# Kernel optimization log

Measured on AMD Instinct MI355X. Metric: run time of the kernel, lower is better.

The kernel has to match this reference:

```python
"""Hybrid decoder trunk with parallel head groups (Hymba-style) mixing a causal
Conformer convolution module and stick-breaking attention.

Inputs:
  x : (BATCH, SEQ, D_MODEL) float32 residual stream
  p : (DEPTH, BATCH, SEQ, PLE_DIM) float32 per-layer input embeddings
  plus stacked per-layer parameters (leading axis DEPTH) and a final norm gain.
Output:
  (BATCH, SEQ, D_MODEL) float32

Per layer i:
  hn = RMSNorm(h)
  u  = hn @ W_in[i]  -> columns split into
       attention group: q, k, v, gate   (ATTN_DIM each, N_HEADS x HEAD_DIM)
       conv group     : glu_value, glu_gate, gate (CONV_DIM each)
  attention: stick-breaking, strictly causal, no positional encoding,
       swept in 128-query blocks; per-head RMSNorm; * silu(gate)
  conv: GLU -> causal depthwise conv (width 31) -> LayerNorm over channels ->
       swish -> pointwise projection; RMSNorm; * silu(gate)
  h = h + concat(attn, conv) @ W_out[i]
  h = h + (p[i] @ W_ple[i]) * sigmoid(RMSNorm(h) @ W_ple_gate[i])
Final RMSNorm.
"""
import jax, jax.numpy as jnp
from jax import lax
import numpy as np

D_MODEL = 1024
BATCH = 8
SEQ = 2048
DEPTH = 2

D_MIX = D_MODEL
ATTN_DIM = D_MIX // 2
CONV_DIM = D_MIX - ATTN_DIM
HEAD_DIM = 64
N_HEADS = ATTN_DIM // HEAD_DIM
CONV_WIDTH = 31
Q_BLOCK = 128
PLE_DIM = 256
D_IN = 4 * ATTN_DIM + 3 * CONV_DIM
EPS = 1e-6


def rms_norm(x, g):
    xf = x.astype(jnp.float32)
    y = xf * lax.rsqrt(jnp.mean(xf * xf, axis=-1, keepdims=True) + EPS)
    return (y * g.astype(jnp.float32)).astype(x.dtype)


def layer_norm(x, g, b):
    xf = x.astype(jnp.float32)
    mu = jnp.mean(xf, axis=-1, keepdims=True)
    xc = xf - mu
    y = xc * lax.rsqrt(jnp.mean(xc * xc, axis=-1, keepdims=True) + EPS)
    return (y * g.astype(jnp.float32) + b.astype(jnp.float32)).astype(x.dtype)


def stick_breaking_attention(q, k, v):
    """q, k, v: (B, S, H, Dh). Strictly causal stick-breaking attention.
    A[t,s] = sigmoid(z_ts) * prod_{s<j<t} (1 - sigmoid(z_tj)), s < t, computed in
    log space with a reverse cumulative sum of log(1 - beta) terms."""
    S = q.shape[1]
    scale = HEAD_DIM ** -0.5
    outs = []
    for blk in range(S // Q_BLOCK):
        q0 = blk * Q_BLOCK
        kend = q0 + Q_BLOCK
        qb = q[:, q0:kend]
        kb = k[:, :kend]
        vb = v[:, :kend]
        z = jnp.einsum('bqhd,bkhd->bhqk', qb, kb).astype(jnp.float32) * scale
        qpos = q0 + jnp.arange(Q_BLOCK)[:, None]
        kpos = jnp.arange(kend)[None, :]
        causal = kpos < qpos
        log_1m_beta = jnp.where(causal, -jax.nn.softplus(z), 0.0)
        suffix = lax.cumsum(log_1m_beta, axis=3, reverse=True) - log_1m_beta
        log_a = jax.nn.log_sigmoid(z) + suffix
        a = jnp.where(causal, jnp.exp(log_a), 0.0)
        outs.append(jnp.einsum('bhqk,bkhd->bqhd', a.astype(v.dtype), vb))
    return jnp.concatenate(outs, axis=1)


def causal_depthwise_conv(x, w, b):
    """x: (B, S, C); w: (CONV_WIDTH, C); b: (C,). Left-padded so out[t] uses x[<=t]."""
    rhs = w[:, None, :].astype(x.dtype)
    y = lax.conv_general_dilated(
        x, rhs, window_strides=(1,), padding=((CONV_WIDTH - 1, 0),),
        dimension_numbers=('NWC', 'WIO', 'NWC'), feature_group_count=x.shape[-1])
    return y + b.astype(x.dtype)


def setup_inputs(seed: int = 0) -> dict:
    key = jax.random.key(seed)
    ks = jax.random.split(key, 16)
    f32 = jnp.float32
    nrm = lambda k, shape, s: jax.random.normal(k, shape, f32) * s
    return {
        "x": nrm(ks[0], (BATCH, SEQ, D_MODEL), 1.0),
        "p": nrm(ks[1], (DEPTH, BATCH, SEQ, PLE_DIM), 1.0),
        "norm_g": 1.0 + nrm(ks[2], (DEPTH, D_MODEL), 0.02),
        "w_in": nrm(ks[3], (DEPTH, D_MODEL, D_IN), D_MODEL ** -0.5),
        "attn_out_g": 1.0 + nrm(ks[4], (DEPTH, HEAD_DIM), 0.02),
        "dw_w": nrm(ks[5], (DEPTH, CONV_WIDTH, CONV_DIM), CONV_WIDTH ** -0.5),
        "dw_b": nrm(ks[6], (DEPTH, CONV_DIM), 0.02),
        "conv_ln_g": 1.0 + nrm(ks[7], (DEPTH, CONV_DIM), 0.02),
        "conv_ln_b": nrm(ks[8], (DEPTH, CONV_DIM), 0.02),
        "w_pw": nrm(ks[9], (DEPTH, CONV_DIM, CONV_DIM), CONV_DIM ** -0.5),
        "conv_out_g": 1.0 + nrm(ks[10], (DEPTH, CONV_DIM), 0.02),
        "w_out": nrm(ks[11], (DEPTH, D_MIX, D_MODEL), D_MIX ** -0.5),
        "ple_norm_g": 1.0 + nrm(ks[12], (DEPTH, D_MODEL), 0.02),
        "w_ple_gate": nrm(ks[13], (DEPTH, D_MODEL, D_MODEL), D_MODEL ** -0.5),
        "w_ple": nrm(ks[14], (DEPTH, PLE_DIM, D_MODEL), PLE_DIM ** -0.5),
        "final_g": 1.0 + nrm(ks[15], (D_MODEL,), 0.02),
    }


def reference(x, p, norm_g, w_in, attn_out_g, dw_w, dw_b, conv_ln_g, conv_ln_b,
              w_pw, conv_out_g, w_out, ple_norm_g, w_ple_gate, w_ple, final_g):
    B, S, _ = x.shape
    split_at = np.cumsum([ATTN_DIM, ATTN_DIM, ATTN_DIM, ATTN_DIM,
                          CONV_DIM, CONV_DIM])
    h = x
    for i in range(DEPTH):
        hn = rms_norm(h, norm_g[i])
        u = hn @ w_in[i]
        q, k, v, g_attn, c_val, c_gate, g_conv = jnp.split(u, split_at, axis=-1)

        heads = lambda t: t.reshape(B, S, N_HEADS, HEAD_DIM)
        o = stick_breaking_attention(heads(q), heads(k), heads(v))
        o = rms_norm(o, attn_out_g[i]).reshape(B, S, ATTN_DIM)
        y_attn = o * jax.nn.silu(g_attn)

        c = c_val * jax.nn.sigmoid(c_gate)
        c = causal_depthwise_conv(c, dw_w[i], dw_b[i])
        c = jax.nn.silu(layer_norm(c, conv_ln_g[i], conv_ln_b[i]))
        c = c @ w_pw[i]
        y_conv = rms_norm(c, conv_out_g[i]) * jax.nn.silu(g_conv)

        y = jnp.concatenate([y_attn, y_conv], axis=-1) @ w_out[i]
        h = h + y

        gate = jax.nn.sigmoid(rms_norm(h, ple_norm_g[i]) @ w_ple_gate[i])
        h = h + (p[i].astype(h.dtype) @ w_ple[i]) * gate
    return rms_norm(h, final_g)
```

## Files before the change

### kernel.hip

```cpp
#include <hip/hip_runtime.h>
#include <hip/hip_cooperative_groups.h>
#include <cstdio>
#include <cstdint>
namespace cg = cooperative_groups;
namespace pg8 {
#define PG8_LAS __attribute__((address_space(3)))
typedef unsigned short bf16_t;
typedef short bf16x8 __attribute__((ext_vector_type(8)));
typedef float f32x4 __attribute__((ext_vector_type(4)));
typedef unsigned u32x4 __attribute__((ext_vector_type(4)));
constexpr int BM = 256, BK = 64, HALF = 128, HTB = HALF * BK * 2  , STAGE_BYTES = 8 * HTB, NXCD = 8, WGM = 8;

__host__ __device__ __forceinline__ int lds_byte(int r, int c) { const int st = (r >> 4) * 2 + (c >> 5), rr = r & 15, cc = c & 31, ob = rr * 64 + cc * 2; return st * 1024 + (ob ^ (((ob >> 9) & 1) << 5)); }
__host__ __device__ __forceinline__ void stage_rc(int b, int& R, int& C) { const int st = b / 1024, sb = b % 1024, swz = sb ^ (((sb >> 9) & 1) << 5); R = (st >> 1) * 16 + swz / 64; C = (st & 1) * 32 + (swz % 64) / 2; }
__host__ __device__ __forceinline__ int perm32(int rho) { const int n = rho >> 4, i = rho & 15; return 8 * (i >> 2) + 4 * n + (i & 3); }

struct Unit { int pm, pn; };
struct Gemm { const bf16_t* A; const bf16_t* Bt; int M, N, K; };

struct StaticOrder {
    int nM, nN, nwg, G, c;
    __host__ __device__ void init(int M, int N, int G_, int c_) { nM = M / BM; nN = N / BM; nwg = nM * nN; G = G_; c = c_; }
    __host__ __device__ bool next(int i, Unit& u) const {
        const long L = (long)i * G + c; if (L >= nwg) return false;
// ... 135 lines not shown
typedef unsigned u32x4 __attribute__((ext_vector_type(4)));
typedef unsigned u32x2 __attribute__((ext_vector_type(2)));
typedef __bf16 bf16x2_t __attribute__((ext_vector_type(2)));

constexpr int NB = 8, SEQ = 2048, DM = 1024, MT = NB * SEQ, DIN = 3584, NH = 8, HD = 64, CWID = 31, PLE = 256, CD = 512;
constexpr float EPS = 1e-6f;
constexpr float QSCALE = 0.125f * 1.4426950408889634f;

constexpr size_t MiB = 1u << 20;
constexpr size_t W_IN = 0, W_PW = 7340032, W_OUT = W_PW + 524288, W_PG = W_OUT + 2097152, W_PLE = W_PG + 2097152, W_LAYER = 12 * MiB;
static_assert(W_PLE + 524288 == W_LAYER, "weight map");
constexpr int UP = 2560, UQ = 0, UK = 512, USGA = 1024, UGLU = 1536, USGC = 2048;
constexpr size_t WS_PB = 24 * MiB, WS_HB = 40 * MiB, WS_Y = 72 * MiB, WS_VT = 104 * MiB, WS_SSA = 120 * MiB, WS_SSB = 121 * MiB, WS_SSC = 122 * MiB, WS_U = 123 * MiB;
constexpr size_t WS_H1B = WS_U  , WS_C2 = 203 * MiB, WS_EB = 219 * MiB, WS_CTL = 252 * MiB, CTL_BYTES = 16384, WS_END = WS_CTL + CTL_BYTES;
static_assert(WS_U + (size_t)MT * UP * 2 <= WS_C2, "ws map");
constexpr int LDS_BYTES = 147456;
constexpr int NPHASE = 12;
#ifndef PROBE_DUP
#define PROBE_DUP 0
#endif

__device__ __forceinline__ unsigned pk2(float lo, float hi) { f32x2 v = {lo, hi}; bf16x2_t b = __builtin_convertvector(v, bf16x2_t); return __builtin_bit_cast(unsigned, b); }
__device__ __forceinline__ float bflo(unsigned u) { return __builtin_bit_cast(float, u << 16); }
__device__ __forceinline__ float bfhi(unsigned u) { return __builtin_bit_cast(float, u & 0xffff0000u); }
__device__ __forceinline__ float fexp2(float x) { return __builtin_amdgcn_exp2f(x); }
__device__ __forceinline__ float flog2(float x) { return __builtin_amdgcn_logf(x); }
__device__ __forceinline__ float frcp(float x) { return __builtin_amdgcn_rcpf(x); }
__device__ __forceinline__ float frsq(float x) { return __builtin_amdgcn_rsqf(x); }
__device__ __forceinline__ float sigmoidf_(float x) { return frcp(1.0f + fexp2(-1.4426950408889634f * x)); }
__device__ __forceinline__ float siluf_(float x) { return x * sigmoidf_(x); }
#define MFMA32(a, b, c) __builtin_amdgcn_mfma_f32_32x32x16_bf16((a), (b), (c), 0, 0, 0)

__device__ __forceinline__ float shx(float v, int m, int lane) { return __builtin_bit_cast(float, __builtin_amdgcn_ds_bpermute((lane ^ m) << 2, __builtin_bit_cast(int, v))); }
__device__ __forceinline__ float wave_sum(float v, int lane) {
#pragma unroll
    for (int o = 1; o < 64; o <<= 1) v += shx(v, o, lane);
    return v;
}
__device__ __forceinline__ float row_rstd(const float* ss, int row, int fq, int lane) {
    const f32x4 p = *(const f32x4*)(ss + (size_t)row * 16 + fq * 4);
    float s = (p[0] + p[1]) + (p[2] + p[3]);
    s += shx(s, 16, lane); s += shx(s, 32, lane);
    return frsq(s * (1.0f / DM) + EPS);
}

struct EpiIn {
    static constexpr bool PERM = true, AFTER_DRAIN = false; static constexpr int MID_T = 0;
    bf16_t* U; bf16_t* VT; const float* ss;
    __device__ __forceinline__ void operator()(const f32x4 (&acc)[2][2][4][2], const pg8::Unit& u, int, int, int, int) const {
        int t_ = threadIdx.x; asm volatile("" : "+v"(t_));
        const int lane = t_ & 63, fr = lane & 15, fq = lane >> 4, wid_ = __builtin_amdgcn_readfirstlane(t_ >> 6), wr = wid_ >> 2, wc = wid_ & 3;
        const int pn = u.pn;
        f32x4 pp[2][4];
#pragma unroll
        for (int ai = 0; ai < 2; ++ai)
#pragma unroll
            for (int m = 0; m < 4; ++m) pp[ai][m] = *(const f32x4*)(ss + (size_t)(u.pm * 256 + ai * 128 + wr * 64 + m * 16 + fr) * 16 + fq * 4);
#pragma unroll
        for (int ai = 0; ai < 2; ++ai)
#pragma unroll
            for (int m = 0; m < 4; ++m) {
                const int row = u.pm * 256 + ai * 128 + wr * 64 + m * 16 + fr;
                float s_ = (pp[ai][m][0] + pp[ai][m][1]) + (pp[ai][m][2] + pp[ai][m][3]);
                s_ += shx(s_, 16, lane); s_ += shx(s_, 32, lane);
                const float rs = frsq(s_ * (1.0f / DM) + EPS);
#pragma unroll
                for (int bj = 0; bj < 2; ++bj) {
                    const int col0 = pn * 256 + bj * 128 + wc * 32 + 8 * fq;
                    f32x4 v0 = acc[ai][bj][m][0] * rs, v1 = acc[ai][bj][m][1] * rs;
                    if (pn < 4) {
                        const float sc = pn < 2 ? QSCALE : 1.0f;
                        v0 = v0 * sc; v1 = v1 * sc;
                        u32x4 w; w[0] = pk2(v0[0], v0[1]); w[1] = pk2(v0[2], v0[3]); w[2] = pk2(v1[0], v1[1]); w[3] = pk2(v1[2], v1[3]);
                        *(u32x4*)(U + (size_t)row * UP + col0) = w;
                    } else if (pn < 6) {
                        const int vc = col0 - 1024, hh = vc >> 6, d0 = vc & 63, b = row >> 11, s = row & 2047;
                        bf16_t* vp = VT + ((size_t)((b * NH + hh) * HD + d0)) * SEQ + s;
                        const unsigned w0 = pk2(v0[0], v0[1]), w1 = pk2(v0[2], v0[3]), w2 = pk2(v1[0], v1[1]), w3 = pk2(v1[2], v1[3]);
                        vp[0 * SEQ] = (bf16_t)(w0 & 0xffffu); vp[1 * SEQ] = (bf16_t)(w0 >> 16);
                        vp[2 * SEQ] = (bf16_t)(w1 & 0xffffu); vp[3 * SEQ] = (bf16_t)(w1 >> 16);
                        vp[4 * SEQ] = (bf16_t)(w2 & 0xffffu); vp[5 * SEQ] = (bf16_t)(w2 >> 16);
                        vp[6 * SEQ] = (bf16_t)(w3 & 0xffffu); vp[7 * SEQ] = (bf16_t)(w3 >> 16);
                    } else if (pn < 8 || pn >= 12) {
                        u32x4 w; w[0] = pk2(siluf_(v0[0]), siluf_(v0[1])); w[1] = pk2(siluf_(v0[2]), siluf_(v0[3]));
                        w[2] = pk2(siluf_(v1[0]), siluf_(v1[1])); w[3] = pk2(siluf_(v1[2]), siluf_(v1[3]));
                        *(u32x4*)(U + (size_t)row * UP + (pn < 8 ? col0 - 512 : col0 - 1024)) = w;
                    } else {
                        const int ch0 = (col0 - 2048) >> 1;
                        u32x2 w; w[0] = pk2(v0[0] * sigmoidf_(v0[1]), v0[2] * sigmoidf_(v0[3])); w[1] = pk2(v1[0] * sigmoidf_(v1[1]), v1[2] * sigmoidf_(v1[3]));
                        *(u32x2*)(U + (size_t)row * UP + UGLU + ch0) = w;
                    }
                }
                asm volatile("" ::: "memory");
            }
    }
};

struct EpiPw {
    static constexpr bool PERM = true, AFTER_DRAIN = false; static constexpr int MID_T = 0;
    const bf16_t* U; bf16_t* Y; const float* cog; float* ssC;
    __device__ __forceinline__ void operator()(const f32x4 (&acc)[2][2][4][2], const pg8::Unit& u, int, int, int, int) const {
        int t_ = threadIdx.x; asm volatile("" : "+v"(t_));
        const int lane = t_ & 63, fr = lane & 15, fq = lane >> 4, wid_ = __builtin_amdgcn_readfirstlane(t_ >> 6), wr = wid_ >> 2, wc = wid_ & 3;
#pragma unroll
        for (int ai = 0; ai < 2; ++ai)
#pragma unroll
            for (int m = 0; m < 4; ++m) {
                const int row = u.pm * 256 + ai * 128 + wr * 64 + m * 16 + fr;
                float sq = 0.f;
#pragma unroll
                for (int bj = 0; bj < 2; ++bj) {
                    const int col0 = u.pn * 256 + bj * 128 + wc * 32 + 8 * fq;
                    const f32x4 v0 = acc[ai][bj][m][0], v1 = acc[ai][bj][m][1];
                    sq += (v0[0] * v0[0] + v0[1] * v0[1]) + (v0[2] * v0[2] + v0[3] * v0[3]) + (v1[0] * v1[0] + v1[1] * v1[1]) + (v1[2] * v1[2] + v1[3] * v1[3]);
                    const f32x4 g0 = *(const f32x4*)(cog + col0), g1 = *(const f32x4*)(cog + col0 + 4);
                    const u32x4 sg = *(const u32x4*)(U + (size_t)row * UP + USGC + col0);
                    u32x4 w;
                    w[0] = pk2(v0[0] * g0[0] * bflo(sg[0]), v0[1] * g0[1] * bfhi(sg[0])); w[1] = pk2(v0[2] * g0[2] * bflo(sg[1]), v0[3] * g0[3] * bfhi(sg[1]));
                    w[2] = pk2(v1[0] * g1[0] * bflo(sg[2]), v1[1] * g1[1] * bfhi(sg[2])); w[3] = pk2(v1[2] * g1[2] * bflo(sg[3]), v1[3] * g1[3] * bfhi(sg[3]));
                    *(u32x4*)(Y + (size_t)row * DM + col0) = w;
                }
                sq += shx(sq, 16, lane); sq += shx(sq, 32, lane);
                if (fq == 0) ssC[(size_t)row * 8 + u.pn * 4 + wc] = sq;
                asm volatile("" ::: "memory");
            }
    }
};

struct EpiE {
    static constexpr bool PERM = true, AFTER_DRAIN = false; static constexpr int MID_T = 0;
    bf16_t* EB;
    __device__ __forceinline__ void operator()(const f32x4 (&acc)[2][2][4][2], const pg8::Unit& u, int, int, int, int) const {
        int t_ = threadIdx.x; asm volatile("" : "+v"(t_));
        const int lane = t_ & 63, fr = lane & 15, fq = lane >> 4, wid_ = __builtin_amdgcn_readfirstlane(t_ >> 6), wr = wid_ >> 2, wc = wid_ & 3;
#pragma unroll
        for (int ai = 0; ai < 2; ++ai)
#pragma unroll
            for (int m = 0; m < 4; ++m) {
                const int row = u.pm * 256 + ai * 128 + wr * 64 + m * 16 + fr;
#pragma unroll
                for (int bj = 0; bj < 2; ++bj) {
                    const int col0 = u.pn * 256 + bj * 128 + wc * 32 + 8 * fq;
                    const f32x4 v0 = acc[ai][bj][m][0], v1 = acc[ai][bj][m][1];
                    u32x4 w; w[0] = pk2(v0[0], v0[1]); w[1] = pk2(v0[2], v0[3]); w[2] = pk2(v1[0], v1[1]); w[3] = pk2(v1[2], v1[3]);
                    *(u32x4*)(EB + (size_t)row * DM + col0) = w;
                }
                asm volatile("" ::: "memory");
            }
    }
};

template <bool BB> struct EpiOut {
    static constexpr bool PERM = true, AFTER_DRAIN = false; static constexpr int MID_T = 8;
    const float* base; const bf16_t* baseb; bf16_t* HB; float* ss; const float* ssC;
    __device__ __forceinline__ void mid(f32x4 (&acc)[2][2][4][2], const pg8::Unit& u) const {
        int t_ = threadIdx.x; asm volatile("" : "+v"(t_));
        const int lane = t_ & 63, fr = lane & 15, fq = lane >> 4, wid_ = __builtin_amdgcn_readfirstlane(t_ >> 6), wr = wid_ >> 2;
        f32x2 pc[2][4];
#pragma unroll
        for (int ai = 0; ai < 2; ++ai)
#pragma unroll
            for (int m = 0; m < 4; ++m) pc[ai][m] = *(const f32x2*)(ssC + (size_t)(u.pm * 256 + ai * 128 + wr * 64 + m * 16 + fr) * 8 + fq * 2);
#pragma unroll
        for (int ai = 0; ai < 2; ++ai)
#pragma unroll
            for (int m = 0; m < 4; ++m) {
                const f32x2 p = pc[ai][m];
                float s = p[0] + p[1];
                s += shx(s, 16, lane); s += shx(s, 32, lane);
                const float rs = frsq(s * (1.0f / CD) + EPS);
#pragma unroll
                for (int bj = 0; bj < 2; ++bj)
#pragma unroll
                    for (int n = 0; n < 2; ++n) acc[ai][bj][m][n] = acc[ai][bj][m][n] * rs;
            }
    }
    __device__ __forceinline__ void operator()(const f32x4 (&acc)[2][2][4][2], const pg8::Unit& u, int, int, int, int) const {
        int t_ = threadIdx.x; asm volatile("" : "+v"(t_));
        const int lane = t_ & 63, fr = lane & 15, fq = lane >> 4, wid_ = __builtin_amdgcn_readfirstlane(t_ >> 6), wr = wid_ >> 2, wc = wid_ & 3;
#pragma unroll
        for (int ai = 0; ai < 2; ++ai)
#pragma unroll
            for (int mp = 0; mp < 2; ++mp) {
                f32x4 bs[2][2][2];
#pragma unroll
                for (int mm = 0; mm < 2; ++mm)
#pragma unroll
                    for (int bj = 0; bj < 2; ++bj) {
                        const size_t off = (size_t)(u.pm * 256 + ai * 128 + wr * 64 + (2 * mp + mm) * 16 + fr) * DM + u.pn * 256 + bj * 128 + wc * 32 + 8 * fq;
                        if constexpr (BB) { const u32x4 r1 = *(const u32x4*)(baseb + off); f32x4 t0 = {bflo(r1[0]), bfhi(r1[0]), bflo(r1[1]), bfhi(r1[1])}, t1 = {bflo(r1[2]), bfhi(r1[2]), bflo(r1[3]), bfhi(r1[3])}; bs[mm][bj][0] = t0; bs[mm][bj][1] = t1; }
                        else { bs[mm][bj][0] = *(const f32x4*)(base + off); bs[mm][bj][1] = *(const f32x4*)(base + off + 4); }
                    }
#pragma unroll
                for (int mm = 0; mm < 2; ++mm) {
                    const int m = 2 * mp + mm;
                    const int row = u.pm * 256 + ai * 128 + wr * 64 + m * 16 + fr;
                    float sq = 0.f;
#pragma unroll
                    for (int bj = 0; bj < 2; ++bj) {
                        const size_t off = (size_t)row * DM + u.pn * 256 + bj * 128 + wc * 32 + 8 * fq;
                        const f32x4 h0 = bs[mm][bj][0] + acc[ai][bj][m][0], h1 = bs[mm][bj][1] + acc[ai][bj][m][1];
                        u32x4 w; w[0] = pk2(h0[0], h0[1]); w[1] = pk2(h0[2], h0[3]); w[2] = pk2(h1[0], h1[1]); w[3] = pk2(h1[2], h1[3]);
                        *(u32x4*)(HB + off) = w;
                        sq += (h0[0] * h0[0] + h0[1] * h0[1]) + (h0[2] * h0[2] + h0[3] * h0[3]) + (h1[0] * h1[0] + h1[1] * h1[1]) + (h1[2] * h1[2] + h1[3] * h1[3]);
                    }
                    sq += shx(sq, 16, lane); sq += shx(sq, 32, lane);
                    if (fq == 0) ss[(size_t)row * 16 + u.pn * 4 + wc] = sq;
                }
                asm volatile("" ::: "memory");
            }
    }
};

template <bool WF> struct EpiGate {
    static constexpr bool PERM = true, AFTER_DRAIN = false; static constexpr int MID_T = 0;
    float* out; const bf16_t* H1; const bf16_t* EB; bf16_t* HB; const float* ss_in; float* ss_out; int dummy;
    __device__ __forceinline__ void operator()(const f32x4 (&acc)[2][2][4][2], const pg8::Unit& u, int, int, int, int) const {
        int t_ = threadIdx.x; asm volatile("" : "+v"(t_));
        const int lane = t_ & 63, fr = lane & 15, fq = lane >> 4, wid_ = __builtin_amdgcn_readfirstlane(t_ >> 6), wr = wid_ >> 2, wc = wid_ & 3;
        f32x4 pp[2][4];
#pragma unroll
        for (int ai = 0; ai < 2; ++ai)
#pragma unroll
            for (int m = 0; m < 4; ++m) pp[ai][m] = *(const f32x4*)(ss_in + (size_t)(u.pm * 256 + ai * 128 + wr * 64 + m * 16 + fr) * 16 + fq * 4);
        float rsv[2][4];
#pragma unroll
        for (int ai = 0; ai < 2; ++ai)
#pragma unroll
            for (int m = 0; m < 4; ++m) {
                float s_ = (pp[ai][m][0] + pp[ai][m][1]) + (pp[ai][m][2] + pp[ai][m][3]);
                s_ += shx(s_, 16, lane); s_ += shx(s_, 32, lane);
                rsv[ai][m] = frsq(s_ * (1.0f / DM) + EPS);
            }
        asm volatile("" ::: "memory");
#pragma unroll
        for (int ai = 0; ai < 2; ++ai)
#pragma unroll
            for (int mp = 0; mp < 2; ++mp) {
                u32x4 bs[2][2], es[2][2];
#pragma unroll
                for (int mm = 0; mm < 2; ++mm)
#pragma unroll
                    for (int bj = 0; bj < 2; ++bj) {
                        const size_t off = (size_t)(u.pm * 256 + ai * 128 + wr * 64 + (2 * mp + mm) * 16 + fr) * DM + u.pn * 256 + bj * 128 + wc * 32 + 8 * fq;
                        bs[mm][bj] = *(const u32x4*)(H1 + off); es[mm][bj] = *(const u32x4*)(EB + off);
                    }
#pragma unroll
                for (int mm = 0; mm < 2; ++mm) {
                    const int m = 2 * mp + mm;
                    const int row = u.pm * 256 + ai * 128 + wr * 64 + m * 16 + fr;
                    const float rs = rsv[ai][m];
                    float sq = 0.f;
#pragma unroll
                    for (int bj = 0; bj < 2; ++bj) {
                        const size_t off = (size_t)row * DM + u.pn * 256 + bj * 128 + wc * 32 + 8 * fq;
                        const f32x4 a0 = acc[ai][bj][m][0] * rs, a1 = acc[ai][bj][m][1] * rs;
                        const u32x4 e = es[mm][bj]; const u32x4 r1 = bs[mm][bj];
                        f32x4 h0 = {bflo(r1[0]), bfhi(r1[0]), bflo(r1[1]), bfhi(r1[1])}, h1 = {bflo(r1[2]), bfhi(r1[2]), bflo(r1[3]), bfhi(r1[3])};
                        h0[0] += bflo(e[0]) * sigmoidf_(a0[0]); h0[1] += bfhi(e[0]) * sigmoidf_(a0[1]); h0[2] += bflo(e[1]) * sigmoidf_(a0[2]); h0[3] += bfhi(e[1]) * sigmoidf_(a0[3]);
                        h1[0] += bflo(e[2]) * sigmoidf_(a1[0]); h1[1] += bfhi(e[2]) * sigmoidf_(a1[1]); h1[2] += bflo(e[3]) * sigmoidf_(a1[2]); h1[3] += bfhi(e[3]) * sigmoidf_(a1[3]);
                        if constexpr (WF) { *(f32x4*)(out + off) = h0; *(f32x4*)(out + off + 4) = h1; }
                        u32x4 w; w[0] = pk2(h0[0], h0[1]); w[1] = pk2(h0[2], h0[3]); w[2] = pk2(h1[0], h1[1]); w[3] = pk2(h1[2], h1[3]);
                        *(u32x4*)(HB + off) = w;
                        sq += (h0[0] * h0[0] + h0[1] * h0[1]) + (h0[2] * h0[2] + h0[3] * h0[3]) + (h1[0] * h1[0] + h1[1] * h1[1]) + (h1[2] * h1[2] + h1[3] * h1[3]);
                    }
                    sq += shx(sq, 16, lane); sq += shx(sq, 32, lane);
                    if (fq == 0) ss_out[(size_t)row * 16 + u.pn * 4 + wc] = sq;
                }
                asm volatile("" ::: "memory");
            }
    }
};

struct SubOrder {
    int nN, nwg, nb, c;
    __device__ void init(int M, int N, int nb_, int c_) { nN = N / 256; nwg = (M / 256) * nN; nb = nb_; c = c_; }
    __device__ bool next(int i, pg8::Unit& u) const { if (c < 0 || c >= nb) return false; const int L = i * nb + c; if (L >= nwg) return false; u.pm = L / nN; u.pn = L % nN; return true; }
    __device__ __forceinline__ void a_ready(const pg8::Unit&) const {}
    __device__ __forceinline__ void done(const pg8::Unit&) const {}
};

template <bool REMAP>
__device__ __forceinline__ void tr_item(const float* W, int K, int N, bf16_t* WT, const float* g, LAS float* scr, int item, int lane, int kshift = 0) {
    const int nblk = N / 32, kb = item / nblk, nb = item % nblk, k0 = 64 * kb, n0 = 32 * nb;
    int src = n0 + (lane & 31);
    if (REMAP) { if (src >= 2048 && src < 3072) { const int jj = src - 2048; src = (jj & 1) ? 2560 + (jj >> 1) : 2048 + (jj >> 1); } }
    float wv[32];
#pragma unroll
    for (int i = 0; i < 32; ++i) { const int kk = 2 * i + (lane >> 5); wv[i] = W[(size_t)((k0 + kk + kshift) & (K - 1)) * N + src]; }
#pragma unroll
    for (int i = 0; i < 32; ++i) { const int kk = 2 * i + (lane >> 5); float v = wv[i]; if (g) v *= g[k0 + kk]; scr[kk * 33 + (lane & 31)] = v; }
    asm volatile("s_waitcnt lgkmcnt(0)" ::: "memory");
    const int c = lane & 7;
#pragma unroll
    for (int j = 0; j < 4; ++j) { const int n = (lane >> 3) + 8 * j; const LAS float* s = scr + (8 * c) * 33 + n;
        u32x4 o; o[0] = pk2(s[0 * 33], s[1 * 33]); o[1] = pk2(s[2 * 33], s[3 * 33]); o[2] = pk2(s[4 * 33], s[5 * 33]); o[3] = pk2(s[6 * 33], s[7 * 33]);
        *(u32x4*)(WT + (size_t)(n0 + n) * K + k0 + 8 * c) = o; }
    asm volatile("s_waitcnt lgkmcnt(0)" ::: "memory");
}

constexpr int AK_STRIDE = 144, AV_STRIDE = 136, A_KBYTES = 64 * AK_STRIDE, A_VBYTES = 64 * AV_STRIDE, A_BUF = 18432;
static_assert(A_KBYTES + A_VBYTES <= A_BUF, "attention LDS buffer");

__device__ __forceinline__ void attn_unit(const bf16_t* U, const bf16_t* VT, bf16_t* Y, const float* aog, int b, int h, int qb, LAS unsigned char* lds) {
    int tid = threadIdx.x; asm volatile("" : "+v"(tid));
    const int wave = __builtin_amdgcn_readfirstlane(tid >> 6), lane = tid & 63, l31 = lane & 31, hi = lane >> 5;
    const int q0 = qb * 256 + wave * 32, t = q0 + l31;
    const size_t trow = (size_t)(b * SEQ + t);
    bf16x8 qf[4];
    {
        const bf16_t* qp = U + trow * UP + UQ + h * HD + 8 * hi;
#pragma unroll
        for (int s = 0; s < 4; ++s) qf[s] = *(const bf16x8*)(qp + 16 * s);
    }
    f32x16 o0, o1;
#pragma unroll
    for (int i = 0; i < 16; ++i) { o0[i] = 0.f; o1[i] = 0.f; }
    float C = 1.f;
    const int ktmax = 4 * qb + 3, wkt = (q0 + 30) >> 6;
    const int srow = tid >> 3, sch = tid & 7;
    const bf16_t* gk = U + (size_t)(b * SEQ + srow) * UP + UK + h * HD + sch * 8;
    const bf16_t* gv = VT + ((size_t)((b * NH + h) * HD + srow)) * SEQ + sch * 8;
    const int kwoff = srow * AK_STRIDE + sch * 16, vwoff = A_KBYTES + srow * AV_STRIDE + sch * 16;
    __syncthreads();
    {
        const u32x4 kr = *(const u32x4*)(gk + (size_t)ktmax * 64 * UP), vr = *(const u32x4*)(gv + ktmax * 64);
        *(LAS u32x4*)(lds + kwoff) = kr;
        u32x2 a = {vr[0], vr[1]}, c = {vr[2], vr[3]};
        *(LAS u32x2*)(lds + vwoff) = a; *(LAS u32x2*)(lds + vwoff + 8) = c;
    }
    __syncthreads();
    int cur = 0;
    LAS unsigned* dflag = (LAS unsigned*)(lds + 2 * A_BUF);
    bool wdone = false;
    for (int kt = ktmax; kt >= 0; --kt) {
        u32x4 kr = {0u, 0u, 0u, 0u}, vr = {0u, 0u, 0u, 0u};
        if (kt > 0) { kr = *(const u32x4*)(gk + (size_t)(kt - 1) * 64 * UP); vr = *(const u32x4*)(gv + (kt - 1) * 64); }
        if (kt <= wkt && !wdone) {
            const LAS unsigned char* kb = lds + cur * A_BUF;
            const LAS unsigned char* vb = kb + A_KBYTES;
            f32x16 p0, p1;
#pragma unroll
            for (int i = 0; i < 16; ++i) { p0[i] = 0.f; p1[i] = 0.f; }
#pragma unroll
            for (int s = 0; s < 4; ++s) {
                const bf16x8 ka = *(const LAS bf16x8*)(kb + l31 * AK_STRIDE + 32 * s + 16 * hi);
                const bf16x8 kc = *(const LAS bf16x8*)(kb + (32 + l31) * AK_STRIDE + 32 * s + 16 * hi);
                p0 = MFMA32(ka, qf[s], p0); p1 = MFMA32(kc, qf[s], p1);
            }
            const int lim0 = t - (64 * kt + 4 * hi), lim1 = lim0 - 32;
            const bool diag = (64 * kt + 63 >= q0);
            f32x16 m0, m1;
            float G0[4], G1[4];
#pragma unroll
            for (int g = 0; g < 4; ++g) {
                float s0 = 1.f, s1 = 1.f;
#pragma unroll
                for (int i = 0; i < 4; ++i) {
                    const int r = 4 * g + i, cr = i + 8 * g;
                    const float e0 = fexp2(fminf(p0[r], 100.f)), e1 = fexp2(fminf(p1[r], 100.f));
                    float r0 = frcp(1.0f + e0), r1 = frcp(1.0f + e1);
                    float b0 = e0 * r0, b1 = e1 * r1;
                    if (diag) { const bool v0 = cr < lim0, v1 = cr < lim1; r0 = v0 ? r0 : 1.f; b0 = v0 ? b0 : 0.f; r1 = v1 ? r1 : 1.f; b1 = v1 ? b1 : 0.f; }
                    m0[r] = r0; m1[r] = r1; p0[r] = b0; p1[r] = b1; s0 *= r0; s1 *= r1;
                }
                G0[g] = s0; G1[g] = s1;
            }
            float X0[4], X1[4];
#pragma unroll
            for (int g = 0; g < 4; ++g) { X0[g] = shx(G0[g], 32, lane); X1[g] = shx(G1[g], 32, lane); }
            float run = C;
#pragma unroll
            for (int g = 3; g >= 0; --g) {
                float a = hi == 0 ? run * X1[g] : run;
#pragma unroll
                for (int i = 3; i >= 0; --i) { const int r = 4 * g + i; const float w = a * p1[r]; a *= m1[r]; p1[r] = w; }
                run *= G1[g] * X1[g];
            }
#pragma unroll
            for (int g = 3; g >= 0; --g) {
                float a = hi == 0 ? run * X0[g] : run;
#pragma unroll
                for (int i = 3; i >= 0; --i) { const int r = 4 * g + i; const float w = a * p0[r]; a *= m0[r]; p0[r] = w; }
                run *= G0[g] * X0[g];
            }
            C = run;
#pragma unroll
            for (int kh = 0; kh < 2; ++kh)
#pragma unroll
                for (int sh = 0; sh < 2; ++sh) {
                    u32x4 xw;
                    if (kh == 0) { xw[0] = pk2(p0[8 * sh + 0], p0[8 * sh + 1]); xw[1] = pk2(p0[8 * sh + 2], p0[8 * sh + 3]); xw[2] = pk2(p0[8 * sh + 4], p0[8 * sh + 5]); xw[3] = pk2(p0[8 * sh + 6], p0[8 * sh + 7]); }
                    else         { xw[0] = pk2(p1[8 * sh + 0], p1[8 * sh + 1]); xw[1] = pk2(p1[8 * sh + 2], p1[8 * sh + 3]); xw[2] = pk2(p1[8 * sh + 4], p1[8 * sh + 5]); xw[3] = pk2(p1[8 * sh + 6], p1[8 * sh + 7]); }
                    const bf16x8 xf = __builtin_bit_cast(bf16x8, xw);
                    const int koff = 2 * (32 * kh + 16 * sh + 4 * hi);
                    {
                        const LAS unsigned char* vp = vb + l31 * AV_STRIDE + koff;
                        const u32x2 lo = *(const LAS u32x2*)vp, hh = *(const LAS u32x2*)(vp + 16);
                        u32x4 vw = {lo[0], lo[1], hh[0], hh[1]};
                        o0 = MFMA32(__builtin_bit_cast(bf16x8, vw), xf, o0);
                    }
                    {
                        const LAS unsigned char* vp = vb + (32 + l31) * AV_STRIDE + koff;
                        const u32x2 lo = *(const LAS u32x2*)vp, hh = *(const LAS u32x2*)(vp + 16);
                        u32x4 vw = {lo[0], lo[1], hh[0], hh[1]};
                        o1 = MFMA32(__builtin_bit_cast(bf16x8, vw), xf, o1);
                    }
                }
        }
        wdone = (__builtin_amdgcn_ballot_w64(C > 7.5e-37f) == 0ull);
        if (lane == 0) dflag[(kt & 1) * 8 + wave] = wdone ? 1u : 0u;
        if (kt > 0) {
            LAS unsigned char* nb = lds + (cur ^ 1) * A_BUF;
            *(LAS u32x4*)(nb + kwoff) = kr;
            u32x2 a = {vr[0], vr[1]}, c = {vr[2], vr[3]};
            *(LAS u32x2*)(nb + vwoff) = a; *(LAS u32x2*)(nb + vwoff + 8) = c;
        }
        __syncthreads();
        cur ^= 1;
        {
            const LAS u32x4* df = (const LAS u32x4*)(dflag + (kt & 1) * 8);
            const u32x4 f0 = df[0], f1 = df[1];
            if ((f0[0] & f0[1] & f0[2] & f0[3] & f1[0] & f1[1] & f1[2] & f1[3]) != 0u) break;
        }
    }
    float sq = 0.f;
#pragma unroll
    for (int i = 0; i < 16; ++i) sq += o0[i] * o0[i] + o1[i] * o1[i];
    sq += shx(sq, 32, lane);
    const float rs = frsq(sq * (1.0f / HD) + EPS);
    const bf16_t* sgp = U + trow * UP + USGA + h * HD;
    bf16_t* yp = Y + trow * DM + 512 + h * HD;
#pragma unroll
    for (int dt = 0; dt < 2; ++dt)
#pragma unroll
        for (int g = 0; g < 4; ++g) {
            const int d0 = 32 * dt + 8 * g + 4 * hi;
            const f32x4 gn = *(const f32x4*)(aog + d0);
            const u32x2 sg = *(const u32x2*)(sgp + d0);
            float v0, v1, v2, v3;
            if (dt == 0) { v0 = o0[4 * g + 0]; v1 = o0[4 * g + 1]; v2 = o0[4 * g + 2]; v3 = o0[4 * g + 3]; }
            else         { v0 = o1[4 * g + 0]; v1 = o1[4 * g + 1]; v2 = o1[4 * g + 2]; v3 = o1[4 * g + 3]; }
            u32x2 w;
            w[0] = pk2(v0 * rs * gn[0] * bflo(sg[0]), v1 * rs * gn[1] * bfhi(sg[0]));
            w[1] = pk2(v2 * rs * gn[2] * bflo(sg[1]), v3 * rs * gn[3] * bfhi(sg[1]));
            *(u32x2*)(yp + d0) = w;
        }
}

constexpr int CT = 32, C_XH = 0, C_XH_BYTES = (CT + 30) * 1024, C_CO = C_XH_BYTES, C_CO_BYTES = CT * CD * 4;
static_assert(C_CO + C_CO_BYTES <= LDS_BYTES, "conv LDS map");

__device__ __forceinline__ void convpre_unit(const bf16_t* U, bf16_t* C2, const float* dww, const float* dwb, const float* lng, const float* lnb, int cu, LAS unsigned char* lds) {
    int tid = threadIdx.x; asm volatile("" : "+v"(tid));
    const int wave = __builtin_amdgcn_readfirstlane(tid >> 6), lane = tid & 63;
    const int r0 = cu * CT, b = r0 >> 11, s0 = r0 & 2047;
    __syncthreads();
    for (int i = tid; i < (CT + 30) * 64; i += 512) {
        const int row = i >> 6, ch = i & 63, s = s0 - 30 + row;
        u32x4 v = {0u, 0u, 0u, 0u};
        if (s >= 0) v = *(const u32x4*)(U + (size_t)(b * SEQ + s) * UP + UGLU + ch * 8);
        *(LAS u32x4*)(lds + C_XH + row * 1024 + ch * 16) = v;
    }
    __syncthreads();
    {
        const int chp = tid & 255, tg = tid >> 8;
        f32x2 w2[CWID];
#pragma unroll
        for (int j = 0; j < CWID; ++j) w2[j] = *(const f32x2*)(dww + (size_t)j * CD + 2 * chp);
        const f32x2 bias = *(const f32x2*)(dwb + 2 * chp);
        const LAS unsigned char* xp = lds + C_XH + (tg * 16) * 1024 + chp * 4;
        f32x2 xv[16 + CWID - 1];
#pragma unroll
        for (int i = 0; i < 16 + CWID - 1; ++i) { const unsigned xu = *(const LAS unsigned*)(xp + i * 1024); f32x2 t2 = {bflo(xu), bfhi(xu)}; xv[i] = t2; }
#pragma unroll
        for (int tt = 0; tt < 16; ++tt) {
            f32x2 a = bias;
#pragma unroll
            for (int j = 0; j < CWID; ++j) a = a + w2[j] * xv[tt + j];
            *(LAS f32x2*)(lds + C_CO + (tg * 16 + tt) * 2048 + chp * 8) = a;
        }
    }
    __syncthreads();
    {
        const f32x4 g0 = *(const f32x4*)(lng + lane * 4), g1 = *(const f32x4*)(lng + 256 + lane * 4);
        const f32x4 b0 = *(const f32x4*)(lnb + lane * 4), b1 = *(const f32x4*)(lnb + 256 + lane * 4);
#pragma unroll
        for (int tt = 0; tt < 4; ++tt) {
            const int tl = wave * 4 + tt;
            f32x4 v0 = *(const LAS f32x4*)(lds + C_CO + tl * 2048 + lane * 16), v1 = *(const LAS f32x4*)(lds + C_CO + tl * 2048 + 1024 + lane * 16);
            const float mean = wave_sum((v0[0] + v0[1]) + (v0[2] + v0[3]) + (v1[0] + v1[1]) + (v1[2] + v1[3]), lane) * (1.0f / CD);
            v0 = v0 - mean; v1 = v1 - mean;
            const float var = wave_sum((v0[0] * v0[0] + v0[1] * v0[1]) + (v0[2] * v0[2] + v0[3] * v0[3]) + (v1[0] * v1[0] + v1[1] * v1[1]) + (v1[2] * v1[2] + v1[3] * v1[3]), lane) * (1.0f / CD);
            const float rs = frsq(var + EPS);
            v0 = v0 * rs * g0 + b0; v1 = v1 * rs * g1 + b1;
            u32x2 wa, wb;
            wa[0] = pk2(siluf_(v0[0]), siluf_(v0[1])); wa[1] = pk2(siluf_(v0[2]), siluf_(v0[3]));
            wb[0] = pk2(siluf_(v1[0]), siluf_(v1[1])); wb[1] = pk2(siluf_(v1[2]), siluf_(v1[3]));
            bf16_t* cp = C2 + (size_t)(r0 + tl) * CD + lane * 4;
            *(u32x2*)cp = wa; *(u32x2*)(cp + 256) = wb;
        }
    }
}

#define XB_TMO      128
#define XB_XCNT(j)  (256  + 64 * (j))
#define XB_XSUB(j)  (1280 + 64 * (j))
#define XB_XGEN(j)  (2304 + 64 * (j))
#define XB_TOP      3328
#define XB_TOPGEN   3392
#define XCD_BAR_WORDS 3456
#define XB_SPIN_CAP (1u << 18)

__device__ __forceinline__ unsigned xb_ld(unsigned* p)              { return __hip_atomic_load(p, __ATOMIC_RELAXED, __HIP_MEMORY_SCOPE_AGENT); }
__device__ __forceinline__ unsigned xb_add(unsigned* p, unsigned v) { return __hip_atomic_fetch_add(p, v, __ATOMIC_RELAXED, __HIP_MEMORY_SCOPE_AGENT); }
__device__ __forceinline__ unsigned xb_xcc_id() { return (unsigned)__builtin_amdgcn_s_getreg((3 << 11) | 20) & 0xFu; }
#define XB_SPIN(cond, bar) do { unsigned _sp = 0; while (cond) { __builtin_amdgcn_s_sleep(1); \
    if ((++_sp & 255u) == 0u) { if (xb_ld(&(bar)[XB_TMO])) break; if (_sp > XB_SPIN_CAP) { atomicAdd(&(bar)[XB_TMO], 1u); break; } } } } while (0)

struct XcdBarrier {
    unsigned* bar; unsigned x;
    volatile LAS unsigned* st;
};

__device__ __forceinline__ XcdBarrier xcd_barrier_post(unsigned* bar, volatile LAS unsigned* st) {
    XcdBarrier b; b.bar = bar; b.x = xb_xcc_id(); b.st = st;
    if (threadIdx.x == 0) (void)xb_add(&bar[XB_XCNT(b.x)], 1u);
    return b;
}
__device__ __forceinline__ void xcd_barrier_complete(unsigned* bar, unsigned x, unsigned& nloc, unsigned& nx) {
    const unsigned G = gridDim.x * gridDim.y * gridDim.z;
    unsigned sum, cnt, mine, sp = 0u;
    for (;;) {
        sum = 0u; cnt = 0u; mine = 0u;
#pragma unroll
        for (unsigned j = 0; j < 16; ++j) { const unsigned c = xb_ld(&bar[XB_XCNT(j)]); sum += c; cnt += (c > 0u) ? 1u : 0u; mine = (j == x) ? c : mine; }
        if (sum == G) break;
        __builtin_amdgcn_s_sleep(1);
        if ((++sp & 255u) == 0u) { if (xb_ld(&bar[XB_TMO])) break; if (sp > XB_SPIN_CAP) { atomicAdd(&bar[XB_TMO], 1u); break; } }
    }
    nloc = mine > 0u ? mine : 1u; nx = cnt > 0u ? cnt : 1u;
}

__device__ __forceinline__ void xcd_barrier(const XcdBarrier& b) {
    asm volatile("s_waitcnt vmcnt(0)" ::: "memory");
    __syncthreads();
    if (threadIdx.x == 0) {
        unsigned* bar = b.bar;
        __builtin_amdgcn_s_waitcnt(0);
        unsigned nloc = b.st[0], nx = b.st[1];
        if (nloc == 0u) { xcd_barrier_complete(bar, b.x, nloc, nx); b.st[0] = nloc; b.st[1] = nx; }
        const unsigned old = xb_add(&bar[XB_XSUB(b.x)], 1u);
        const unsigned gen = old / nloc;
        if (old + 1u == (gen + 1u) * nloc) {
            __builtin_amdgcn_fence(__ATOMIC_RELEASE, "agent");
            asm volatile("s_waitcnt vmcnt(0)" ::: "memory");
            const unsigned og = xb_add(&bar[XB_TOP], 1u);
            const unsigned tg = og / nx;
            if (og + 1u == (tg + 1u) * nx) xb_add(&bar[XB_TOPGEN], 1u);
            else XB_SPIN(xb_ld(&bar[XB_TOPGEN]) == tg, bar);
            __builtin_amdgcn_fence(__ATOMIC_ACQUIRE, "agent");
            xb_add(&bar[XB_XGEN(b.x)], 1u);
            asm volatile("s_waitcnt vmcnt(0)" ::: "memory");
        } else {
            XB_SPIN(xb_ld(&bar[XB_XGEN(b.x)]) == gen, bar);
            __builtin_amdgcn_fence(__ATOMIC_ACQUIRE, "agent");
            asm volatile("s_waitcnt vmcnt(0)" ::: "memory");
        }
    }
    __syncthreads();
}

struct Params { const float* in[16]; float* out; unsigned char* ws; int ph_lo, ph_hi; };

template <int ph>
__device__ __forceinline__ void run_phase(const Params& P, LAS unsigned char* lds) {
    const int G = gridDim.x, bid = blockIdx.x;
    unsigned char* ws = P.ws;
    const float* x = P.in[0];
    float* out = P.out;
    bf16_t* HB = (bf16_t*)(ws + WS_HB); bf16_t* H1B = (bf16_t*)(ws + WS_H1B); bf16_t* Ub = (bf16_t*)(ws + WS_U); bf16_t* VT = (bf16_t*)(ws + WS_VT); bf16_t* Yb = (bf16_t*)(ws + WS_Y);
    bf16_t* C2 = (bf16_t*)(ws + WS_C2); bf16_t* EB = (bf16_t*)(ws + WS_EB);
    float* ssA = (float*)(ws + WS_SSA); float* ssB = (float*)(ws + WS_SSB); float* ssC = (float*)(ws + WS_SSC);
    int tid = threadIdx.x; asm volatile("" : "+v"(tid));
    const int lane = tid & 63, wave = __builtin_amdgcn_readfirstlane(tid >> 6);
    const int gw = bid * 8 + wave, NGW = G * 8;
    if constexpr (ph == 0) {
        LAS float* scr = (LAS float*)(lds + wave * 16384);
        for (int it = gw; it < 2 * 3072; it += NGW) {
            const int l = it / 3072; int r = it - l * 3072;
            unsigned char* wb = ws + (size_t)l * W_LAYER;
            if (r < 1792) { tr_item<true>(P.in[3] + (size_t)l * DM * DIN, DM, DIN, (bf16_t*)(wb + W_IN), P.in[2] + l * DM, scr, r, lane); continue; } r -= 1792;
            if (r < 128) { tr_item<false>(P.in[9] + (size_t)l * CD * CD, CD, CD, (bf16_t*)(wb + W_PW), nullptr, scr, r, lane); continue; } r -= 128;
            if (r < 512) { tr_item<false>(P.in[11] + (size_t)l * DM * DM, DM, DM, (bf16_t*)(wb + W_OUT), nullptr, scr, r, lane, 512); continue; } r -= 512;
            if (r < 512) { tr_item<false>(P.in[13] + (size_t)l * DM * DM, DM, DM, (bf16_t*)(wb + W_PG), P.in[12] + l * DM, scr, r, lane); continue; } r -= 512;
            tr_item<false>(P.in[14] + (size_t)l * PLE * DM, PLE, DM, (bf16_t*)(wb + W_PLE), nullptr, scr, r, lane);
        }
        for (int row = gw; row < MT; row += 2 * NGW) {
            const int row2 = row + NGW;
            const f32x4* xr = (const f32x4*)(x + (size_t)row * DM) + lane;
            const f32x4* xr2 = (const f32x4*)(x + (size_t)(row2 < MT ? row2 : row) * DM) + lane;
            f32x4 va[4], vb[4];
#pragma unroll
            for (int j = 0; j < 4; ++j) { va[j] = xr[64 * j]; vb[j] = xr2[64 * j]; }
            u32x2* ob = (u32x2*)(HB + (size_t)row * DM) + lane;
            float s = 0.f, s2 = 0.f;
#pragma unroll
            for (int j = 0; j < 4; ++j) { const f32x4 v = va[j]; s += (v[0] * v[0] + v[1] * v[1]) + (v[2] * v[2] + v[3] * v[3]); u32x2 w; w[0] = pk2(v[0], v[1]); w[1] = pk2(v[2], v[3]); ob[64 * j] = w; }
            s = wave_sum(s, lane);
            if (lane < 16) ssA[(size_t)row * 16 + lane] = (lane == 0) ? s : 0.f;
            if (row2 < MT) {
                u32x2* ob2 = (u32x2*)(HB + (size_t)row2 * DM) + lane;
#pragma unroll
                for (int j = 0; j < 4; ++j) { const f32x4 v = vb[j]; s2 += (v[0] * v[0] + v[1] * v[1]) + (v[2] * v[2] + v[3] * v[3]); u32x2 w; w[0] = pk2(v[0], v[1]); w[1] = pk2(v[2], v[3]); ob2[64 * j] = w; }
                s2 = wave_sum(s2, lane);
                if (lane < 16) ssA[(size_t)row2 * 16 + lane] = (lane == 0) ? s2 : 0.f;
            }
        }
        {
            const f32x4* pp = (const f32x4*)P.in[1]; u32x2* pb = (u32x2*)(ws + WS_PB);
            const int NV = 2 * MT * PLE / 4, stp = G * 512;
            for (int i = bid * 512 + tid; i < NV; i += 4 * stp) {
                f32x4 v[4];
#pragma unroll
                for (int j = 0; j < 4; ++j) { const int ii = i + j * stp; v[j] = pp[ii < NV ? ii : i]; }
#pragma unroll
                for (int j = 0; j < 4; ++j) { const int ii = i + j * stp; if (ii < NV) { u32x2 w; w[0] = pk2(v[j][0], v[j][1]); w[1] = pk2(v[j][2], v[j][3]); pb[ii] = w; } }
            }
        }
    } else if constexpr (ph == NPHASE - 1) {
        const float* fg = P.in[15];
        for (int row = gw; row < MT; row += 2 * NGW) {
            const int row2 = row + NGW; const bool has2 = row2 < MT; const int r2 = has2 ? row2 : row;
            const u32x4* hr = (const u32x4*)(HB + (size_t)row * DM) + lane; const u32x4* hr2 = (const u32x4*)(HB + (size_t)r2 * DM) + lane;
            const u32x4 a0 = hr[0], a1 = hr[64], b0 = hr2[0], b1 = hr2[64];
            const float p1 = (lane < 16) ? ssA[(size_t)row * 16 + lane] : 0.f, p2 = (lane < 16) ? ssA[(size_t)r2 * 16 + lane] : 0.f;
            const f32x4 g0 = *(const f32x4*)(fg + 8 * lane), g1 = *(const f32x4*)(fg + 8 * lane + 4), g2 = *(const f32x4*)(fg + 512 + 8 * lane), g3 = *(const f32x4*)(fg + 512 + 8 * lane + 4);
            const float rs = frsq(wave_sum(p1, lane) * (1.0f / DM) + EPS), rs2 = frsq(wave_sum(p2, lane) * (1.0f / DM) + EPS);
            float* o = out + (size_t)row * DM + 8 * lane;
            { f32x4 t0 = {bflo(a0[0]), bfhi(a0[0]), bflo(a0[1]), bfhi(a0[1])}, t1 = {bflo(a0[2]), bfhi(a0[2]), bflo(a0[3]), bfhi(a0[3])}, t2 = {bflo(a1[0]), bfhi(a1[0]), bflo(a1[1]), bfhi(a1[1])}, t3 = {bflo(a1[2]), bfhi(a1[2]), bflo(a1[3]), bfhi(a1[3])};
              *(f32x4*)o = t0 * rs * g0; *(f32x4*)(o + 4) = t1 * rs * g1; *(f32x4*)(o + 512) = t2 * rs * g2; *(f32x4*)(o + 516) = t3 * rs * g3; }
            if (has2) {
                float* o2 = out + (size_t)row2 * DM + 8 * lane;
                f32x4 t0 = {bflo(b0[0]), bfhi(b0[0]), bflo(b0[1]), bfhi(b0[1])}, t1 = {bflo(b0[2]), bfhi(b0[2]), bflo(b0[3]), bfhi(b0[3])}, t2 = {bflo(b1[0]), bfhi(b1[0]), bflo(b1[1]), bfhi(b1[1])}, t3 = {bflo(b1[2]), bfhi(b1[2]), bflo(b1[3]), bfhi(b1[3])};
                *(f32x4*)o2 = t0 * rs2 * g0; *(f32x4*)(o2 + 4) = t1 * rs2 * g1; *(f32x4*)(o2 + 512) = t2 * rs2 * g2; *(f32x4*)(o2 + 516) = t3 * rs2 * g3;
            }
        }
    } else {
        constexpr int l = (ph - 1) / 5, k = (ph - 1) % 5;
        unsigned char* wb = ws + (size_t)l * W_LAYER;
        if constexpr (k == 0) {
            pg8::Gemm g{HB, (const bf16_t*)(wb + W_IN), MT, DIN, DM}; pg8::StaticOrder S; S.init(MT, DIN, G, bid);
            EpiIn E{Ub, VT, ssA};
            pg8::gemm_phase<EpiIn, pg8::StaticOrder, true, true>(lds, g, S, E, threadIdx.x);
        } else if constexpr (k == 1) {
            const float* aog = P.in[4] + l * HD;
            const float* dww = P.in[5] + (size_t)l * CWID * CD; const float* dwb = P.in[6] + l * CD;
            const float* lng = P.in[7] + l * CD; const float* lnb = P.in[8] + l * CD;
            for (int it = bid; it < 256; it += G) {
                const int bh = it >> 2, pr = it & 3, b = bh >> 3, h = bh & 7;
#pragma unroll 1
                for (int uu = 0; uu < ((PROBE_DUP & 2) ? 4 : 2); ++uu) attn_unit(Ub, VT, Yb, aog, b, h, (uu & 1) == 0 ? 7 - pr : pr, lds);
#pragma unroll 1
                for (int uu = 0; uu < ((PROBE_DUP & 4) ? 4 : 2); ++uu) convpre_unit(Ub, C2, dww, dwb, lng, lnb, 2 * it + (uu & 1), lds);
            }
            __syncthreads();
        } else if constexpr (k == 2) {
            const int nb0 = G / 2;
            {
                pg8::Gemm g{C2, (const bf16_t*)(wb + W_PW), MT, CD, CD}; SubOrder S; S.init(MT, CD, nb0, bid);
                EpiPw E{Ub, Yb, P.in[10] + l * CD, ssC};
                pg8::gemm_phase<EpiPw, SubOrder, true, true>(lds, g, S, E, threadIdx.x);
            }
            {
                pg8::Gemm g{(const bf16_t*)(ws + WS_PB) + (size_t)l * MT * PLE, (const bf16_t*)(wb + W_PLE), MT, DM, PLE}; SubOrder S; S.init(MT, DM, G - nb0, bid - nb0);
                EpiE E{EB};
                int t2 = threadIdx.x; asm volatile("" : "+v"(t2));
                pg8::gemm_phase<EpiE, SubOrder, true, true>(lds, g, S, E, t2);
            }
        } else if constexpr (k == 3) {
            pg8::Gemm g{Yb, (const bf16_t*)(wb + W_OUT), MT, DM, DM}; pg8::StaticOrder S; S.init(MT, DM, G, bid);
            EpiOut<(l > 0)> E{x, HB, H1B, ssB, ssC};
            pg8::gemm_phase<EpiOut<(l > 0)>, pg8::StaticOrder, true, true>(lds, g, S, E, threadIdx.x);
        } else {
            pg8::Gemm g{H1B, (const bf16_t*)(wb + W_PG), MT, DM, DM}; pg8::StaticOrder S; S.init(MT, DM, G, bid);
            EpiGate<false> E{out, H1B, EB, HB, ssB, ssA, 0};
            pg8::gemm_phase<EpiGate<false>, pg8::StaticOrder, true, true>(lds, g, S, E, threadIdx.x);
            if constexpr ((PROBE_DUP & 128) != 0) { int t3 = threadIdx.x; asm volatile("" : "+v"(t3)); pg8::gemm_phase<EpiGate<false>, pg8::StaticOrder, true, true>(lds, g, S, E, t3); }
        }
    }
}

__global__ void __launch_bounds__(512, 2) fwd(Params P) {
    extern __shared__ __attribute__((aligned(16))) unsigned char lds_raw[];
    LAS unsigned char* lds = (LAS unsigned char*)lds_raw;
    const int lo = P.ph_lo, hi = P.ph_hi;
    volatile LAS unsigned* st = (volatile LAS unsigned*)(lds + LDS_BYTES - 64);
    if (threadIdx.x < 16) st[threadIdx.x] = 0u;
    __syncthreads();
    const XcdBarrier bar = xcd_barrier_post((unsigned*)(P.ws + WS_CTL), st);
#define PROBE_PH(k) ((((PROBE_DUP) & 8) && (k) == 0) || (((PROBE_DUP) & 1) && (k) == 1) || (((PROBE_DUP) & 32) && ((k) == 3 || (k) == 8)) || (((PROBE_DUP) & 16) && (k) == 4))
#define SEAM() do { if (hi > NPHASE) cg::this_grid().sync(); else xcd_barrier(bar); } while (0)
#define PHASE(k) if (lo <= (k) && (k) < hi) { run_phase<(k)>(P, lds); if constexpr (PROBE_PH(k)) { __syncthreads(); run_phase<(k)>(P, lds); } \
        if constexpr (((PROBE_DUP) & 64) != 0) { SEAM(); } if ((k) + 1 < hi) SEAM(); }
    PHASE(0) PHASE(1) PHASE(2) PHASE(3) PHASE(4) PHASE(5) PHASE(6) PHASE(7) PHASE(8) PHASE(9) PHASE(10) PHASE(11)
#undef PHASE
#undef SEAM
}

#ifndef MK_N_LAUNCHES
#define MK_N_LAUNCHES 1
#endif
extern "C" void kernel_launch(void* const* d_in, const int* in_sizes, int n_in, void* d_out, int out_size, void* d_ws, size_t ws_size, hipStream_t stream) {
    static int grid = 0;
    if (grid == 0) {
        if (n_in != 16 || out_size != MT * DM || ws_size < WS_END) { fprintf(stderr, "kernel_launch: unexpected shapes (n_in %d, out %d, ws %zu)\n", n_in, out_size, ws_size); grid = -1; return; }
        int dev = 0, cus = 0, per_cu = 0;
        (void)hipGetDevice(&dev);
        (void)hipDeviceGetAttribute(&cus, hipDeviceAttributeMultiprocessorCount, dev);
        if (hipFuncSetAttribute((const void*)fwd, hipFuncAttributeMaxDynamicSharedMemorySize, LDS_BYTES) != hipSuccess) { fprintf(stderr, "kernel_launch: hipFuncSetAttribute failed\n"); grid = -1; return; }
        if (hipOccupancyMaxActiveBlocksPerMultiprocessor(&per_cu, (const void*)fwd, 512, LDS_BYTES) != hipSuccess || per_cu < 1) { fprintf(stderr, "kernel_launch: occupancy query says %d\n", per_cu); per_cu = 1; }
        (void)hipGetLastError();
        grid = cus * 1;
        if (grid <= 0) grid = 256;
    }
    if (grid < 0) return;
    if (hipMemsetAsync((unsigned char*)d_ws + WS_CTL, 0, CTL_BYTES, stream) != hipSuccess) { fprintf(stderr, "kernel_launch: memset of barrier words failed\n"); return; }
    Params p{};
    for (int i = 0; i < 16; ++i) p.in[i] = (const float*)d_in[i];
    p.out = (float*)d_out; p.ws = (unsigned char*)d_ws;
#if MK_N_LAUNCHES == 1
    p.ph_lo = 0; p.ph_hi = NPHASE;
    void* args[] = {&p};
    hipError_t e = hipLaunchCooperativeKernel((const void*)fwd, dim3(grid), dim3(512), args, LDS_BYTES, stream);
    if (e != hipSuccess) fprintf(stderr, "kernel_launch: cooperative launch failed: %s (grid %d)\n", hipGetErrorString(e), grid);
#else
    for (int ph = 0; ph < NPHASE; ++ph) {
        p.ph_lo = ph; p.ph_hi = ph + 1;
        hipLaunchKernelGGL(fwd, dim3(grid), dim3(512), LDS_BYTES, stream, p);
    }
#endif
}
```

Before: 754.7 us.

## Make stick-breaking attention per-wave with private LDS tiles and no block barriers

Attention is restructured so each wave independently processes one 32-query block. Previously eight waves cooperated on a 256-query unit and synchronised on shared double-buffered K/V tiles. Each wave now stages its own 64-key K/V tile in a private LDS region, register-prefetches the next tile, and exits early on its own underflow ballot. Work items are distributed over all waves globally with a reversed ordering in the second half to balance causal load. This removes __syncthreads and the cross-wave done-flag exchange, and lets waves stop individually, at the cost of eight times more K/V global loads per block and higher register pressure from the 8-deep prefetch arrays. A probe flag for repeating all phases is also added.

```diff
diff --git a/kernel.hip b/kernel.hip
--- a/kernel.hip
+++ b/kernel.hip
@@ -461,10 +461,12 @@
 constexpr int AK_STRIDE = 144, AV_STRIDE = 136, A_KBYTES = 64 * AK_STRIDE, A_VBYTES = 64 * AV_STRIDE, A_BUF = 18432;
 static_assert(A_KBYTES + A_VBYTES <= A_BUF, "attention LDS buffer");
 
-__device__ __forceinline__ void attn_unit(const bf16_t* U, const bf16_t* VT, bf16_t* Y, const float* aog, int b, int h, int qb, LAS unsigned char* lds) {
+constexpr int AW_BYTES = A_KBYTES + A_VBYTES;
+static_assert(8 * AW_BYTES <= LDS_BYTES - 64, "attention LDS");
+__device__ __forceinline__ void attn_wave(const bf16_t* U, const bf16_t* VT, bf16_t* Y, const float* aog, int b, int h, int qblk, LAS unsigned char* lds) {
     int tid = threadIdx.x; asm volatile("" : "+v"(tid));
     const int wave = __builtin_amdgcn_readfirstlane(tid >> 6), lane = tid & 63, l31 = lane & 31, hi = lane >> 5;
-    const int q0 = qb * 256 + wave * 32, t = q0 + l31;
+    const int q0 = qblk * 32, t = q0 + l31;
     const size_t trow = (size_t)(b * SEQ + t);
     bf16x8 qf[4];
     {
@@ -476,28 +478,28 @@
 #pragma unroll
     for (int i = 0; i < 16; ++i) { o0[i] = 0.f; o1[i] = 0.f; }
     float C = 1.f;
-    const int ktmax = 4 * qb + 3, wkt = (q0 + 30) >> 6;
-    const int srow = tid >> 3, sch = tid & 7;
+    const int ktmax = (q0 + 30) >> 6;
+    const int srow = lane >> 3, sch = lane & 7;
     const bf16_t* gk = U + (size_t)(b * SEQ + srow) * UP + UK + h * HD + sch * 8;
     const bf16_t* gv = VT + ((size_t)((b * NH + h) * HD + srow)) * SEQ + sch * 8;
-    const int kwoff = srow * AK_STRIDE + sch * 16, vwoff = A_KBYTES + srow * AV_STRIDE + sch * 16;
-    __syncthreads();
-    {
-        const u32x4 kr = *(const u32x4*)(gk + (size_t)ktmax * 64 * UP), vr = *(const u32x4*)(gv + ktmax * 64);
-        *(LAS u32x4*)(lds + kwoff) = kr;
-        u32x2 a = {vr[0], vr[1]}, c = {vr[2], vr[3]};
-        *(LAS u32x2*)(lds + vwoff) = a; *(LAS u32x2*)(lds + vwoff + 8) = c;
-    }
-    __syncthreads();
-    int cur = 0;
-    LAS unsigned* dflag = (LAS unsigned*)(lds + 2 * A_BUF);
-    bool wdone = false;
+    LAS unsigned char* kb = lds + wave * AW_BYTES;
+    LAS unsigned char* vb = kb + A_KBYTES;
+    const int kwoff = srow * AK_STRIDE + sch * 16, vwoff = srow * AV_STRIDE + sch * 16;
+    u32x4 kr[8], vr[8];
+#pragma unroll
+    for (int i = 0; i < 8; ++i) { kr[i] = *(const u32x4*)(gk + (size_t)(ktmax * 64 + 8 * i) * UP); vr[i] = *(const u32x4*)(gv + (size_t)(8 * i) * SEQ + ktmax * 64); }
     for (int kt = ktmax; kt >= 0; --kt) {
-        u32x4 kr = {0u, 0u, 0u, 0u}, vr = {0u, 0u, 0u, 0u};
-        if (kt > 0) { kr = *(const u32x4*)(gk + (size_t)(kt - 1) * 64 * UP); vr = *(const u32x4*)(gv + (kt - 1) * 64); }
-        if (kt <= wkt && !wdone) {
-            const LAS unsigned char* kb = lds + cur * A_BUF;
-            const LAS unsigned char* vb = kb + A_KBYTES;
+#pragma unroll
+        for (int i = 0; i < 8; ++i) {
+            *(LAS u32x4*)(kb + kwoff + 8 * i * AK_STRIDE) = kr[i];
+            u32x2 a = {vr[i][0], vr[i][1]}, c = {vr[i][2], vr[i][3]};
+            *(LAS u32x2*)(vb + vwoff + 8 * i * AV_STRIDE) = a; *(LAS u32x2*)(vb + vwoff + 8 * i * AV_STRIDE + 8) = c;
+        }
+        if (kt > 0) {
+#pragma unroll
+            for (int i = 0; i < 8; ++i) { kr[i] = *(const u32x4*)(gk + (size_t)((kt - 1) * 64 + 8 * i) * UP); vr[i] = *(const u32x4*)(gv + (size_t)(8 * i) * SEQ + (kt - 1) * 64); }
+        }
+        {
             f32x16 p0, p1;
 #pragma unroll
             for (int i = 0; i < 16; ++i) { p0[i] = 0.f; p1[i] = 0.f; }
@@ -567,21 +569,7 @@
                     }
                 }
         }
-        wdone = (__builtin_amdgcn_ballot_w64(C > 7.5e-37f) == 0ull);
-        if (lane == 0) dflag[(kt & 1) * 8 + wave] = wdone ? 1u : 0u;
-        if (kt > 0) {
-            LAS unsigned char* nb = lds + (cur ^ 1) * A_BUF;
-            *(LAS u32x4*)(nb + kwoff) = kr;
-            u32x2 a = {vr[0], vr[1]}, c = {vr[2], vr[3]};
-            *(LAS u32x2*)(nb + vwoff) = a; *(LAS u32x2*)(nb + vwoff + 8) = c;
-        }
-        __syncthreads();
-        cur ^= 1;
-        {
-            const LAS u32x4* df = (const LAS u32x4*)(dflag + (kt & 1) * 8);
-            const u32x4 f0 = df[0], f1 = df[1];
-            if ((f0[0] & f0[1] & f0[2] & f0[3] & f1[0] & f1[1] & f1[2] & f1[3]) != 0u) break;
-        }
+        if (__builtin_amdgcn_ballot_w64(C > 7.5e-37f) == 0ull) break;
     }
     float sq = 0.f;
 #pragma unroll
@@ -816,10 +804,15 @@
             const float* aog = P.in[4] + l * HD;
             const float* dww = P.in[5] + (size_t)l * CWID * CD; const float* dwb = P.in[6] + l * CD;
             const float* lng = P.in[7] + l * CD; const float* lnb = P.in[8] + l * CD;
+#pragma unroll 1
+            for (int rep_ = 0; rep_ < ((PROBE_DUP & 2) ? 2 : 1); ++rep_)
+#pragma unroll 1
+                for (int item = gw; item < NB * NH * (SEQ / 32); item += NGW) {
+                    const int bh = item >> 6, qq = item & 63, qblk = (item >= NB * NH * (SEQ / 64)) ? 63 - qq : qq;
+                    attn_wave(Ub, VT, Yb, aog, bh >> 3, bh & 7, qblk, lds);
+                }
+            __syncthreads();
             for (int it = bid; it < 256; it += G) {
-                const int bh = it >> 2, pr = it & 3, b = bh >> 3, h = bh & 7;
-#pragma unroll 1
-                for (int uu = 0; uu < ((PROBE_DUP & 2) ? 4 : 2); ++uu) attn_unit(Ub, VT, Yb, aog, b, h, (uu & 1) == 0 ? 7 - pr : pr, lds);
 #pragma unroll 1
                 for (int uu = 0; uu < ((PROBE_DUP & 4) ? 4 : 2); ++uu) convpre_unit(Ub, C2, dww, dwb, lng, lnb, 2 * it + (uu & 1), lds);
             }
@@ -863,6 +856,7 @@
 #define PHASE(k) if (lo <= (k) && (k) < hi) { run_phase<(k)>(P, lds); if constexpr (PROBE_PH(k)) { __syncthreads(); run_phase<(k)>(P, lds); } \
         if constexpr (((PROBE_DUP) & 64) != 0) { SEAM(); } if ((k) + 1 < hi) SEAM(); }
     PHASE(0) PHASE(1) PHASE(2) PHASE(3) PHASE(4) PHASE(5) PHASE(6) PHASE(7) PHASE(8) PHASE(9) PHASE(10) PHASE(11)
+    if constexpr (((PROBE_DUP) & 256) != 0) { SEAM(); PHASE(0) PHASE(1) PHASE(2) PHASE(3) PHASE(4) PHASE(5) PHASE(6) PHASE(7) PHASE(8) PHASE(9) PHASE(10) PHASE(11) }
 #undef PHASE
 #undef SEAM
 }
```

Measured after the change: 740.0 us. No clear change (-1.9%).
